# Optimization experiments

Hardware: AMD Instinct MI355X
Metric: run time of the kernel (lower is better)

The kernel has to match this reference:

```python
import jax, jax.numpy as jnp
from jax import lax

D_MODEL = 1024
BATCH = 2
SEQ = 16384
DEPTH = 2

CONV_DIM = 512
CONV_WIDTH = 3
NSA_HEADS = 8
NSA_GROUPS = 2
HEADS_PER_GROUP = NSA_HEADS // NSA_GROUPS
HEAD_DIM = 64
ROT_DIM = HEAD_DIM // 4
ROPE_THETA = 500000.0
CMP_BLOCK = 32
CMP_STRIDE = 16
CMP_HIDDEN = 256
SLC_BLOCK = 64
N_SELECT = 16
WINDOW = 512
MEM_LEN = 256
MEM_HEADS = 4
MEM_HEAD_DIM = 128
D_FF = 2816
Q_BLOCK = 128
EPS = 1e-6
NEG = -1e30
BIG = 1e30
SPLIT_SIZES = (CONV_DIM, CONV_DIM, CONV_DIM, NSA_HEADS * HEAD_DIM, 6 * NSA_GROUPS * HEAD_DIM, 3 * NSA_HEADS, MEM_HEADS * MEM_HEAD_DIM, 3 * D_MODEL)
MIX_IN = 3 * CONV_DIM + NSA_HEADS * HEAD_DIM + 6 * NSA_GROUPS * HEAD_DIM + 3 * NSA_HEADS + MEM_HEADS * MEM_HEAD_DIM + 3 * D_MODEL


def rms_norm(x, g):
    xf = x.astype(jnp.float32)
    y = xf * lax.rsqrt(jnp.mean(xf * xf, axis=-1, keepdims=True) + EPS)
    return (y * g.astype(jnp.float32)).astype(x.dtype)


def swiglu(h, w_in, w_out):
    a, b = jnp.split(h @ w_in, 2, axis=-1)
    return (jax.nn.silu(a) * b) @ w_out


def rope_tables(positions):
    inv_freq = ROPE_THETA ** (-jnp.arange(0, ROT_DIM, 2, dtype=jnp.float32) / ROT_DIM)
    ang = positions.astype(jnp.float32)[..., None] * inv_freq
    return jnp.cos(ang)[:, :, None, :], jnp.sin(ang)[:, :, None, :]


def partial_rope(t, cos, sin):
    half = ROT_DIM // 2
    t1, t2, rest = t[..., :half], t[..., half:ROT_DIM], t[..., ROT_DIM:]
    return jnp.concatenate([t1 * cos - t2 * sin, t2 * cos + t1 * sin, rest], axis=-1)


def masked_softmax(s, mask):
    s = jnp.where(mask, s.astype(jnp.float32), NEG)
    m = jnp.max(s, axis=-1, keepdims=True)
    p = jnp.where(mask, jnp.exp(s - m), 0.0)
    return p / jnp.maximum(jnp.sum(p, axis=-1, keepdims=True), 1e-30)


def short_conv(v, w):
    return lax.conv_general_dilated(v, w[:, None, :].astype(v.dtype), window_strides=(1,),
                                    padding=[(CONV_WIDTH - 1, 0)],
                                    dimension_numbers=('NWC', 'WIO', 'NWC'),
                                    feature_group_count=v.shape[-1])


def compress(t, pos_emb, w1, b1, w2):
    b, s, g, d = t.shape
    chunks = t.reshape(b, s // CMP_STRIDE, CMP_STRIDE, g, d)
    blocks = jnp.concatenate([chunks[:, :-1], chunks[:, 1:]], axis=2)
    blocks = blocks + pos_emb[None, None, :, None, :]
    flat = jnp.moveaxis(blocks, 3, 2).reshape(b, -1, g, CMP_BLOCK * d)
    return jax.nn.gelu(flat @ w1 + b1) @ w2


def cmp_to_slc_matrix(n_cmp, n_slc):
    i = jnp.arange(n_cmp)[:, None] * CMP_STRIDE
    j = jnp.arange(n_slc)[None, :] * SLC_BLOCK
    ov = jnp.minimum(i + CMP_BLOCK, j + SLC_BLOCK) - jnp.maximum(i, j)
    return jnp.maximum(ov, 0).astype(jnp.float32) / CMP_BLOCK


def nsa_attention(q, q_rot, k_cmp, v_cmp, k_slc, v_slc, k_win, v_win, gates):
    b, s, h, d = q.shape
    n_cmp = k_cmp.shape[1]
    n_slc = s // SLC_BLOCK
    top = min(N_SELECT, n_slc)
    scale = HEAD_DIM ** -0.5
    q_plain_g = q.reshape(b, s, NSA_GROUPS, HEADS_PER_GROUP, d)
    q_rot_g = q_rot.reshape(b, s, NSA_GROUPS, HEADS_PER_GROUP, d)
    kc = jnp.transpose(k_cmp, (0, 2, 1, 3))
    vc = jnp.transpose(v_cmp, (0, 2, 1, 3))
    cmp_end = jnp.arange(n_cmp) * CMP_STRIDE + CMP_BLOCK - 1
    overlap = cmp_to_slc_matrix(n_cmp, n_slc)
    ks_blocks = k_slc.reshape(b, n_slc, SLC_BLOCK, NSA_GROUPS, d).transpose(0, 3, 1, 2, 4)
    vs_blocks = v_slc.reshape(b, n_slc, SLC_BLOCK, NSA_GROUPS, d).transpose(0, 3, 1, 2, 4)
    pad = ((0, 0), (WINDOW, 0), (0, 0), (0, 0))
    kw_pad = jnp.pad(k_win, pad)
    vw_pad = jnp.pad(v_win, pad)
    bi = jnp.arange(b)[:, None, None, None]
    gi = jnp.arange(NSA_GROUPS)[None, :, None, None]
    blk = jnp.arange(n_slc)

    def block(start):
        t = start + jnp.arange(Q_BLOCK)
        qp = lax.dynamic_slice_in_dim(q_plain_g, start, Q_BLOCK, axis=1)
        qr = lax.dynamic_slice_in_dim(q_rot_g, start, Q_BLOCK, axis=1)
        s_c = jnp.einsum('bqghd,bgnd->bghqn', qp, kc) * scale
        p_c = masked_softmax(s_c, cmp_end[None, :] <= t[:, None])
        o_c = jnp.einsum('bghqn,bgnd->bqghd', p_c.astype(vc.dtype), vc)
        imp = jnp.einsum('bghqn,nj->bgqj', p_c, overlap)
        cur = (t // SLC_BLOCK)[:, None]
        forced = (blk == 0) | (blk == cur) | (blk == cur - 1)
        imp = jnp.where(blk > cur, NEG, jnp.where(forced, BIG, imp))
        _, idx = lax.top_k(imp, top)
        ks = ks_blocks[bi, gi, idx].reshape(b, NSA_GROUPS, Q_BLOCK, top * SLC_BLOCK, d)
        vs = vs_blocks[bi, gi, idx].reshape(b, NSA_GROUPS, Q_BLOCK, top * SLC_BLOCK, d)
        kpos = (idx[..., None] * SLC_BLOCK + jnp.arange(SLC_BLOCK)).reshape(b, NSA_GROUPS, Q_BLOCK, top * SLC_BLOCK)
        m_s = kpos <= t[None, None, :, None]
        s_s = jnp.einsum('bqghd,bgqld->bghql', qr, ks) * scale
        p_s = masked_softmax(s_s, m_s[:, :, None])
        o_s = jnp.einsum('bghql,bgqld->bqghd', p_s.astype(vs.dtype), vs)
        kw = lax.dynamic_slice_in_dim(kw_pad, start, WINDOW + Q_BLOCK, axis=1)
        vw = lax.dynamic_slice_in_dim(vw_pad, start, WINDOW + Q_BLOCK, axis=1)
        wpos = start - WINDOW + jnp.arange(WINDOW + Q_BLOCK)
        m_w = (wpos[None, :] >= 0) & (wpos[None, :] <= t[:, None]) & (wpos[None, :] > t[:, None] - WINDOW)
        s_w = jnp.einsum('bqghd,bkgd->bghqk', qr, kw) * scale
        p_w = masked_softmax(s_w, m_w)
        o_w = jnp.einsum('bghqk,bkgd->bqghd', p_w.astype(vw.dtype), vw)
        g = lax.dynamic_slice_in_dim(gates, start, Q_BLOCK, axis=1)
        return g[..., 0:1] * o_c + g[..., 1:2] * o_s + g[..., 2:3] * o_w

    out = lax.map(block, jnp.arange(s // Q_BLOCK) * Q_BLOCK)
    return jnp.moveaxis(out, 0, 1).reshape(b, s, h * d)


def token_mixer(h, mem, cos, sin, mem_g, w_in, conv_w, cmp_pos_k, cmp_pos_v,
                ck_w1, ck_b1, ck_w2, cv_w1, cv_b1, cv_w2,
                w_mem_kv, w_br_conv, w_br_nsa, w_br_mem, w_out):
    b, s, _ = h.shape
    points, acc = [], 0
    for n in SPLIT_SIZES[:-1]:
        acc += n
        points.append(acc)
    u, bg, cg, q, kv, nsa_g, q_mem, merge_g = jnp.split(h @ w_in, points, axis=-1)
    cos = cos.astype(h.dtype)
    sin = sin.astype(h.dtype)
    y_conv = bg * short_conv(cg * u, conv_w)
    q = q.reshape(b, s, NSA_HEADS, HEAD_DIM)
    kv = kv.reshape(b, s, 6, NSA_GROUPS, HEAD_DIM)
    k_cmp = compress(kv[:, :, 0], cmp_pos_k, ck_w1, ck_b1, ck_w2)
    v_cmp = compress(kv[:, :, 1], cmp_pos_v, cv_w1, cv_b1, cv_w2)
    k_slc = partial_rope(kv[:, :, 2], cos, sin)
    k_win = partial_rope(kv[:, :, 4], cos, sin)
    q_rot = partial_rope(q, cos, sin)
    gates = jax.nn.sigmoid(nsa_g).reshape(b, s, NSA_GROUPS, HEADS_PER_GROUP, 3)
    y_nsa = nsa_attention(q, q_rot, k_cmp, v_cmp, k_slc, kv[:, :, 3], k_win, kv[:, :, 5], gates)
    m_len = mem.shape[1]
    mkv = (rms_norm(mem, mem_g) @ w_mem_kv).reshape(b, m_len, 2, MEM_HEADS, MEM_HEAD_DIM)
    q_m = q_mem.reshape(b, s, MEM_HEADS, MEM_HEAD_DIM)
    s_m = jnp.einsum('bshd,bmhd->bhsm', q_m, mkv[:, :, 0]).astype(jnp.float32) * (MEM_HEAD_DIM ** -0.5)
    p_m = jax.nn.softmax(s_m, axis=-1)
    y_mem = jnp.einsum('bhsm,bmhd->bshd', p_m.astype(mkv.dtype), mkv[:, :, 1]).reshape(b, s, MEM_HEADS * MEM_HEAD_DIM)
    g_conv, g_nsa, g_mem = jnp.split(jax.nn.sigmoid(merge_g), 3, axis=-1)
    merged = g_conv * (y_conv @ w_br_conv) + g_nsa * (y_nsa @ w_br_nsa) + g_mem * (y_mem @ w_br_mem)
    return merged @ w_out


def setup_inputs(seed: int = 0) -> dict:
    key = jax.random.key(seed)
    keys = iter(jax.random.split(key, 40))
    L = DEPTH

    def dense(shape, fan_in):
        return jax.random.normal(next(keys), shape, jnp.float32) * fan_in ** -0.5

    def gain(shape):
        return 1.0 + 0.05 * jax.random.normal(next(keys), shape, jnp.float32)

    def small(shape, scale):
        return scale * jax.random.normal(next(keys), shape, jnp.float32)

    x = jax.random.normal(next(keys), (BATCH, SEQ, D_MODEL), jnp.float32)
    mem = jax.random.normal(next(keys), (BATCH, MEM_LEN, D_MODEL), jnp.float32)
    offset = jax.random.randint(next(keys), (BATCH, 1), 0, 4096, dtype=jnp.int32)
    positions = (jnp.arange(SEQ, dtype=jnp.int32)[None, :] + offset).astype(jnp.int32)
    return {
        'x': x,
        'mem': mem,
        'positions': positions,
        'ffn1_norm_pre': gain((L, D_MODEL)),
        'ffn1_norm_post': gain((L, D_MODEL)),
        'ffn1_w_in': dense((L, D_MODEL, 2 * D_FF), D_MODEL),
        'ffn1_w_out': dense((L, D_FF, D_MODEL), D_FF),
        'mix_norm_pre': gain((L, D_MODEL)),
        'mix_norm_post': gain((L, D_MODEL)),
        'mem_norm': gain((L, D_MODEL)),
        'w_mix_in': dense((L, D_MODEL, MIX_IN), D_MODEL),
        'conv_w': dense((L, CONV_WIDTH, CONV_DIM), CONV_WIDTH),
        'cmp_pos_k': small((L, CMP_BLOCK, HEAD_DIM), 0.1),
        'cmp_pos_v': small((L, CMP_BLOCK, HEAD_DIM), 0.1),
        'cmp_k_w1': dense((L, CMP_BLOCK * HEAD_DIM, CMP_HIDDEN), CMP_BLOCK * HEAD_DIM),
        'cmp_k_b1': small((L, CMP_HIDDEN), 0.01),
        'cmp_k_w2': dense((L, CMP_HIDDEN, HEAD_DIM), CMP_HIDDEN),
        'cmp_v_w1': dense((L, CMP_BLOCK * HEAD_DIM, CMP_HIDDEN), CMP_BLOCK * HEAD_DIM),
        'cmp_v_b1': small((L, CMP_HIDDEN), 0.01),
        'cmp_v_w2': dense((L, CMP_HIDDEN, HEAD_DIM), CMP_HIDDEN),
        'w_mem_kv': dense((L, D_MODEL, 2 * MEM_HEADS * MEM_HEAD_DIM), D_MODEL),
        'w_branch_conv': dense((L, CONV_DIM, D_MODEL), CONV_DIM),
        'w_branch_nsa': dense((L, NSA_HEADS * HEAD_DIM, D_MODEL), NSA_HEADS * HEAD_DIM),
        'w_branch_mem': dense((L, MEM_HEADS * MEM_HEAD_DIM, D_MODEL), MEM_HEADS * MEM_HEAD_DIM),
        'w_mix_out': dense((L, D_MODEL, D_MODEL), D_MODEL),
        'ffn2_norm_pre': gain((L, D_MODEL)),
        'ffn2_norm_post': gain((L, D_MODEL)),
        'ffn2_w_in': dense((L, D_MODEL, 2 * D_FF), D_MODEL),
        'ffn2_w_out': dense((L, D_FF, D_MODEL), D_FF),
    }


def reference(x, mem, positions, ffn1_norm_pre, ffn1_norm_post, ffn1_w_in, ffn1_w_out,
              mix_norm_pre, mix_norm_post, mem_norm, w_mix_in, conv_w,
              cmp_pos_k, cmp_pos_v, cmp_k_w1, cmp_k_b1, cmp_k_w2, cmp_v_w1, cmp_v_b1, cmp_v_w2,
              w_mem_kv, w_branch_conv, w_branch_nsa, w_branch_mem, w_mix_out,
              ffn2_norm_pre, ffn2_norm_post, ffn2_w_in, ffn2_w_out):
    cos, sin = rope_tables(positions)
    for l in range(DEPTH):
# ... rest of the reference not shown
```

## Files before the change

### kernel.hip

```cpp
#include <hip/hip_runtime.h>
#include <hip/hip_cooperative_groups.h>
#include <cstdio>
#include <cstdint>
namespace cg = cooperative_groups;

#define LAS __attribute__((address_space(3)))
typedef unsigned short bf16_t;
typedef short bf16x8 __attribute__((ext_vector_type(8)));
typedef float f32x4 __attribute__((ext_vector_type(4)));
typedef float f32x16 __attribute__((ext_vector_type(16)));
typedef unsigned u32x4 __attribute__((ext_vector_type(4)));
typedef unsigned u32x2 __attribute__((ext_vector_type(2)));

constexpr int NBATCH = 2, S_ = 16384, T_ = NBATCH * S_, DM = 1024, FF = 2816, PP = 3584, GP = 3072, YP = 1536;
constexpr int NWAVES = 8;
constexpr float EPS = 1e-6f;
constexpr int PC_Q = 1536, PC_KV = 2048, PC_QM = 2816, PC_NG = 3328;

constexpr size_t MiB = 1u << 20;
constexpr size_t WS_W1IN = 0, WS_W1OUT = 11 * MiB, WS_WMIX = WS_W1OUT + 11 * MiB / 2, WS_WG = WS_WMIX + 7 * MiB, WS_WBR = WS_WG + 6 * MiB, WS_WOUT = WS_WBR + 3 * MiB,
                 WS_W2IN = WS_WOUT + 2 * MiB, WS_W2OUT = WS_W2IN + 11 * MiB, WS_WC1 = WS_W2OUT + 11 * MiB / 2  , WS_WMKV = WS_WC1 + 2 * MiB,
                 WS_MEMN = WS_WMKV + 2 * MiB, WS_MKV = WS_MEMN + 1 * MiB, WS_CB = WS_MKV + 1 * MiB  , WS_CBP = WS_CB + 8192  , WS_BAR = WS_CB + 8192 + 131072  ;
static_assert(WS_CB == 57 * MiB, "ws map");
constexpr size_t WS_ROPE = 58 * MiB, WS_MEMK = 60 * MiB, WS_MEMV = WS_MEMK + MiB / 2, WS_KCMP = 61 * MiB, WS_VCMP = WS_KCMP + MiB / 2, WS_CMPH = 62 * MiB,
// ... 538 lines not shown
template <int MODE> __device__ __forceinline__ void flash_run(const bf16x8* kb, const bf16x8* vb, const bf16x8 (&q)[4], int nsteps, const LAS unsigned* list, int base, int t, int t0, int qi, int hi, float& m, float& l, f32x16 (&O)[2]) {
    if (nsteps <= 0) return;
    bf16x8 kA[4], vA[4], kB[4], vB[4], kC[4], vC[4]; int x0A, x0B, x0C, vmA, vmB, vmC; unsigned spA, spB, spC;
#define FR_LOAD(S, KF, VF, X0, SP, VM) do { int tile_; const int sn_ = ((S) < nsteps) ? (S) : nsteps - 1; flash_desc<MODE>(sn_, list, base, t, t0, qi, hi, tile_, X0, SP, VM); \
        flash_load(kb + (size_t)tile_ * 256, vb + (size_t)tile_ * 256, KF, VF); } while (0)
    FR_LOAD(0, kA, vA, x0A, spA, vmA); FR_LOAD(1, kB, vB, x0B, spB, vmB);
#pragma unroll 1
    for (int s = 0; s < nsteps; s += 3) {
        FR_LOAD(s + 2, kC, vC, x0C, spC, vmC); flash_compute(vmA != 0, kA, vA, q, x0A, spA, m, l, O); if (s + 1 >= nsteps) break;
        FR_LOAD(s + 3, kA, vA, x0A, spA, vmA); flash_compute(vmB != 0, kB, vB, q, x0B, spB, m, l, O); if (s + 2 >= nsteps) break;
        FR_LOAD(s + 4, kB, vB, x0B, spB, vmB); flash_compute(vmC != 0, kC, vC, q, x0C, spC, m, l, O);
    }
#undef FR_LOAD
}

typedef float f32x4v __attribute__((ext_vector_type(4)));
__device__ __forceinline__ f32x4v mfma16(bf16x8 a, bf16x8 b, f32x4v c) { return __builtin_amdgcn_mfma_f32_16x16x32_bf16(a, b, c, 0, 0, 0); }
__device__ __forceinline__ float xq_max(float v) { const auto r = __builtin_amdgcn_permlane16_swap(__float_as_uint(v), __float_as_uint(v), false, false); return xhalf_max(fmaxf(__uint_as_float(r[0]), __uint_as_float(r[1]))); }
__device__ __forceinline__ float xq_sum(float v) { const auto r = __builtin_amdgcn_permlane16_swap(__float_as_uint(v), __float_as_uint(v), false, false); return xhalf_sum(__uint_as_float(r[0]) + __uint_as_float(r[1])); }
__device__ __forceinline__ void flash16_load(const bf16x8* kp, const bf16x8* vp, bf16x8 (&kf)[4], bf16x8 (&vf)[4]) {
#pragma unroll
    for (int s = 0; s < 4; ++s) kf[s] = kp[s * 64];
#pragma unroll
    for (int s = 0; s < 4; ++s) vf[s] = vp[s * 64];
    __builtin_amdgcn_sched_barrier(0);
}
__device__ __forceinline__ void flash16_compute(bool domask, const bf16x8 (&kf)[4], const bf16x8 (&vf)[4], const bf16x8 (&q)[2], int x0, unsigned span, float& m, float& l, f32x4v (&O)[4]) {
    f32x4v s0 = {0.f, 0.f, 0.f, 0.f}, s1 = {0.f, 0.f, 0.f, 0.f};
    s0 = mfma16(kf[0], q[0], s0); s1 = mfma16(kf[2], q[0], s1);
    s0 = mfma16(kf[1], q[1], s0); s1 = mfma16(kf[3], q[1], s1);
    float sc[8] = {s0[0], s0[1], s0[2], s0[3], s1[0], s1[1], s1[2], s1[3]};
    if (domask) {
#pragma unroll
        for (int j = 0; j < 8; ++j) sc[j] = ((unsigned)(x0 + j) <= span) ? sc[j] : -1e30f;
    }
    float mx = fmaxf(fmaxf(fmaxf(sc[0], sc[1]), fmaxf(sc[2], sc[3])), fmaxf(fmaxf(sc[4], sc[5]), fmaxf(sc[6], sc[7])));
    mx = xq_max(mx);
    const float mn = fmaxf(m, mx);
    if (__ballot(mn > m) != 0ull) {
        const float alpha = ex2(m - mn); l *= alpha;
#pragma unroll
        for (int dt = 0; dt < 4; ++dt) O[dt] = O[dt] * alpha;
    }
    m = mn;
    const float msub = (mn < -1e29f) ? 0.f : mn;
    float p[8], ps = 0.f;
#pragma unroll
    for (int j = 0; j < 8; ++j) { p[j] = ex2(sc[j] - msub); ps += p[j]; }
    l += ps;
    const bf16x8 pb = pack_p(p);
#pragma unroll
    for (int dt = 0; dt < 4; ++dt) O[dt] = mfma16(vf[dt], pb, O[dt]);
}
__device__ __forceinline__ void flash16_desc(int s, const LAS unsigned* list, int t, int tmin, int qi4, int fq, int& grp, int& x0, unsigned& span, int& vm) {
    const unsigned e = (unsigned)__builtin_amdgcn_readfirstlane((int)list[s >> 1]);
    grp = 2 * (int)(e & 0xffffu) + (s & 1);
    const bool my = ((e >> 16) >> qi4) & 1u; const int up = my ? (t - 32 * grp) : -1;
    x0 = up < 0 ? 64 : 8 * fq; span = up < 0 ? 0u : (unsigned)up;
    vm = (32 * grp + 31 <= tmin && (e >> 16) == 0xFu) ? 0 : 1;
}
__device__ __forceinline__ void flash16_run(const bf16x8* kb, const bf16x8* vb, const bf16x8 (&q)[2], int nsteps, const LAS unsigned* list, int t, int tmin, int qi4, int fq, float& m, float& l, f32x4v (&O)[4]) {
    if (nsteps <= 0) return;
    bf16x8 kA[4], vA[4], kB[4], vB[4], kC[4], vC[4]; int x0A, x0B, x0C, vmA, vmB, vmC; unsigned spA, spB, spC;
#define F16_LOAD(S, KF, VF, X0, SP, VM) do { int grp_; const int sn_ = ((S) < nsteps) ? (S) : nsteps - 1; flash16_desc(sn_, list, t, tmin, qi4, fq, grp_, X0, SP, VM); \
        flash16_load(kb + (size_t)grp_ * 256, vb + (size_t)grp_ * 256, KF, VF); } while (0)
    F16_LOAD(0, kA, vA, x0A, spA, vmA); F16_LOAD(1, kB, vB, x0B, spB, vmB);
#pragma unroll 1
    for (int s = 0; s < nsteps; s += 3) {
        F16_LOAD(s + 2, kC, vC, x0C, spC, vmC); flash16_compute(vmA != 0, kA, vA, q, x0A, spA, m, l, O); if (s + 1 >= nsteps) break;
        F16_LOAD(s + 3, kA, vA, x0A, spA, vmA); flash16_compute(vmB != 0, kB, vB, q, x0B, spB, m, l, O); if (s + 2 >= nsteps) break;
        F16_LOAD(s + 4, kB, vB, x0B, spB, vmB); flash16_compute(vmC != 0, kC, vC, q, x0C, spC, m, l, O);
    }
#undef F16_LOAD
}

__device__ __forceinline__ unsigned wave_max_u32(unsigned v) {
#pragma unroll
    for (int o = 1; o < 16; o <<= 1) { const unsigned t = (unsigned)__shfl_xor((int)v, o); v = v > t ? v : t; }
    { const auto r = __builtin_amdgcn_permlane16_swap(v, v, false, false); v = r[0] > r[1] ? r[0] : r[1]; }
    { const auto r = __builtin_amdgcn_permlane32_swap(v, v, false, false); v = r[0] > r[1] ? r[0] : r[1]; }
    return v;
}

__device__ __forceinline__ void nsa_tile(const Ctx& C, int b, int g, int t0) {
    const bf16_t* P = (const bf16_t*)(C.ws + WS_R1); bf16_t* Y = (bf16_t*)(C.ws + WS_Y);
    int lane_ = C.lane; asm volatile("" : "+v"(lane_));
    const int lane = lane_, r = lane & 31, hi = lane >> 5, qi = r >> 2, h = r & 3, head = g * 4 + h, bg = b * 2 + g;
    const int t = t0 + qi; const size_t tok = (size_t)b * S_ + t;
    LAS float* imp = (LAS float*)(C.lds + C.wave * 16640);
    LAS float* ost = (LAS float*)(C.lds + C.wave * 16640 + 8448) + lane;
    const float QS = 0.18033688011112042f;
    bf16x8 qf[4], qr[4];
    {
        const bf16_t* qp = P + tok * PP + PC_Q + head * 64;
#pragma unroll
        for (int s = 0; s < 4; ++s) qf[s] = scale_q(*(const u32x4*)(qp + 16 * s + 8 * hi), QS);
        const u32x4 mv4 = *(const u32x4*)(qp + 8 * hi), pv4 = *(const u32x4*)(qp + 8 * (hi ^ 1));
        const float* rt = (const float*)(C.ws + WS_ROPE) + tok * 16;
        const f32x4 ca = *(const f32x4*)rt, cb2 = *(const f32x4*)(rt + 4), sa = *(const f32x4*)(rt + 8), sb = *(const f32x4*)(rt + 12);
        const float cs[8] = {ca.x, ca.y, ca.z, ca.w, cb2.x, cb2.y, cb2.z, cb2.w}, sn[8] = {sa.x, sa.y, sa.z, sa.w, sb.x, sb.y, sb.z, sb.w};
        const float mv[8] = {bf_lo(mv4.x), bf_hi(mv4.x), bf_lo(mv4.y), bf_hi(mv4.y), bf_lo(mv4.z), bf_hi(mv4.z), bf_lo(mv4.w), bf_hi(mv4.w)};
        const float pp[8] = {bf_lo(pv4.x), bf_hi(pv4.x), bf_lo(pv4.y), bf_hi(pv4.y), bf_lo(pv4.z), bf_hi(pv4.z), bf_lo(pv4.w), bf_hi(pv4.w)};
        const float sg = hi ? 1.f : -1.f; float o[8];
#pragma unroll
        for (int e = 0; e < 8; ++e) o[e] = (mv[e] * cs[e] + sg * pp[e] * sn[e]) * QS;
        qr[0] = pack_p(o); qr[1] = qf[1]; qr[2] = qf[2]; qr[3] = qf[3];
    }
    const bf16_t* gp = P + tok * PP + PC_NG + head * 3;
    const float gc = sigm(bf1(gp[0])), gs = sigm(bf1(gp[1])), gw = sigm(bf1(gp[2]));

    const int cur = t0 >> 6;
    {
        const int nvq = (t >= 31) ? ((t - 31) >> 4) + 1 : 0;
        const int tl = t0 + 7, nvmax = (tl >= 31) ? ((tl - 31) >> 4) + 1 : 0, ntile = (nvmax + 31) >> 5;
        const bf16x8* kb = (const bf16x8*)(C.ws + WS_KCMP) + (size_t)bg * 32 * 4 * 64 + lane;
        const bf16x8* vb = (const bf16x8*)(C.ws + WS_VCMP) + (size_t)bg * 64 * 2 * 64 + lane;
        float m1 = -1e30f, l1 = 0.f;
#define CMP_P1(KF, KT) do { \
            f32x16 sc; _Pragma("unroll") for (int i = 0; i < 16; ++i) sc[i] = 0.f; \
            _Pragma("unroll") for (int s = 0; s < 4; ++s) sc = mfma32(KF[s], qf[s], sc); \
            const int up = nvq - 1 - 32 * (KT); const int x0 = up < 0 ? 64 : 8 * hi; const unsigned span = up < 0 ? 0u : (unsigned)up; \
            float mx = -1e30f; bool ok[16]; \
            _Pragma("unroll") for (int i = 0; i < 16; ++i) { ok[i] = (unsigned)(x0 + i + (i >= 8 ? 8 : 0)) <= span; sc[i] = ok[i] ? sc[i] : -1e30f; mx = fmaxf(mx, sc[i]); } \
            mx = xhalf_max(mx); \
            const float mn = fmaxf(m1, mx); float ps = 0.f; \
            _Pragma("unroll") for (int i = 0; i < 16; ++i) ps += ok[i] ? ex2(sc[i] - mn) : 0.f; \
            l1 = l1 * ex2(m1 - mn) + ps; m1 = mn; } while (0)
        if (ntile > 0) {
            bf16x8 kA[4], kB[4];
#pragma unroll
            for (int s = 0; s < 4; ++s) kA[s] = kb[s * 64];
#pragma unroll 1
            for (int kt = 0; kt < ntile; kt += 2) {
                { const int kn = (kt + 1 < ntile) ? kt + 1 : ntile - 1;
#pragma unroll
                  for (int s = 0; s < 4; ++s) kB[s] = kb[kn * 256 + s * 64]; }
                __builtin_amdgcn_sched_barrier(0);
                CMP_P1(kA, kt);
                if (kt + 1 >= ntile) break;
                { const int kn = (kt + 2 < ntile) ? kt + 2 : ntile - 1;
#pragma unroll
                  for (int s = 0; s < 4; ++s) kA[s] = kb[kn * 256 + s * 64]; }
                __builtin_amdgcn_sched_barrier(0);
                CMP_P1(kB, kt + 1);
            }
        }
#undef CMP_P1
        l1 = xhalf_sum(l1);
        const float inv = 1.f / fmaxf(l1, 1e-30f);
        for (int e = lane; e < 8 * 264; e += 64) imp[e] = 0.f;
        LDS_WAIT();
        f32x16 O[2];
#pragma unroll
        for (int i = 0; i < 16; ++i) { O[0][i] = 0.f; O[1][i] = 0.f; }
#define CMP_P2(KF, VF, KT) do { \
            f32x16 sc; _Pragma("unroll") for (int i = 0; i < 16; ++i) sc[i] = 0.f; \
            _Pragma("unroll") for (int s = 0; s < 4; ++s) sc = mfma32(KF[s], qf[s], sc); \
            const int up = nvq - 1 - 32 * (KT); const int x0 = up < 0 ? 64 : 8 * hi; const unsigned span = up < 0 ? 0u : (unsigned)up; \
            float p[16]; \
// ... 22 lines not shown
#pragma unroll
                  for (int s = 0; s < 4; ++s) vA[s] = vb[kt * 256 + s * 64]; }
                __builtin_amdgcn_sched_barrier(0);
                CMP_P2(kA, vA, kt);
                if (kt + 1 >= ntile) break;
                { const int kn = (kt + 2 < ntile) ? kt + 2 : ntile - 1;
#pragma unroll
                  for (int s = 0; s < 4; ++s) kA[s] = kb[kn * 256 + s * 64];
#pragma unroll
                  for (int s = 0; s < 4; ++s) vA[s] = vb[(kt + 1) * 256 + s * 64]; }
                __builtin_amdgcn_sched_barrier(0);
                CMP_P2(kB, vA, kt + 1);
            }
        }
#undef CMP_P2
#pragma unroll
        for (int i = 0; i < 16; ++i) { ost[i * 64] = gc * O[0][i]; ost[(16 + i) * 64] = gc * O[1][i]; }
        LDS_WAIT();
    }

    unsigned bmv[4];
    if (cur <= 15) {
#pragma unroll
        for (int c = 0; c < 4; ++c) bmv[c] = (lane + 64 * c <= cur) ? 0xFFu : 0u;
    } else {
        unsigned key[8][4];
#pragma unroll
        for (int q2 = 0; q2 < 8; ++q2)
#pragma unroll
            for (int c = 0; c < 4; ++c) { const int j = lane + 64 * c; const bool cand = (j >= 1) && (j < cur - 1); const float v = imp[q2 * 264 + j];
                key[q2][c] = cand ? ((__float_as_uint(v) & 0xFFFFFF00u) | (unsigned)(255 - j)) : 0u; }
#pragma unroll
        for (int c = 0; c < 4; ++c) bmv[c] = 0u;
#pragma unroll 1
        for (int round = 0; round < 13; ++round) {
#pragma unroll
            for (int q2 = 0; q2 < 8; ++q2) {
                unsigned mx = key[q2][0]; mx = mx > key[q2][1] ? mx : key[q2][1]; mx = mx > key[q2][2] ? mx : key[q2][2]; mx = mx > key[q2][3] ? mx : key[q2][3];
                const unsigned w = wave_max_u32(mx);
#pragma unroll
                for (int c = 0; c < 4; ++c) { const bool win = (key[q2][c] == w) && (w != 0u); key[q2][c] = win ? 0u : key[q2][c]; bmv[c] |= win ? (1u << q2) : 0u; }
            }
        }
#pragma unroll
        for (int c = 0; c < 4; ++c) { const int j = lane + 64 * c; if (j == 0 || j == cur || j == cur - 1) bmv[c] = 0xFFu; }
    }

    {
        LAS unsigned* list = (LAS unsigned*)imp;
        LAS float* ostb = (LAS float*)(C.lds + C.wave * 16640 + 8448);
        const int q16 = lane & 15, fq = lane >> 4, qi4 = q16 >> 2, head4 = g * 4 + (q16 & 3);
        const bf16x8* kb = (const bf16x8*)(C.ws + WS_KSLC) + (size_t)bg * 512 * 256 + lane;
        const bf16x8* vb = (const bf16x8*)(C.ws + WS_VSLC) + (size_t)bg * 512 * 256 + lane;
#pragma unroll 1
        for (int sub = 0; sub < 2; ++sub) {
            int nblk = 0;
#pragma unroll
            for (int c = 0; c < 4; ++c) {
                const unsigned nib = (bmv[c] >> (4 * sub)) & 0xFu;
                const unsigned long long mk = __ballot(nib != 0u);
                const int pos = nblk + (int)__builtin_amdgcn_mbcnt_hi((unsigned)(mk >> 32), __builtin_amdgcn_mbcnt_lo((unsigned)mk, 0u));
                if (nib != 0u) list[pos] = (unsigned)(lane + 64 * c) | (nib << 16);
                nblk += __builtin_popcountll(mk);
            }
            LDS_WAIT();
            const int tmin = t0 + 4 * sub, t4 = tmin + qi4; const size_t tok4 = (size_t)b * S_ + t4;
            bf16x8 q16f[2];
            {
                const bf16_t* qp = P + tok4 * PP + PC_Q + head4 * 64;
                q16f[1] = scale_q(*(const u32x4*)(qp + 32 + 8 * fq), QS);
                const u32x4 mv4 = *(const u32x4*)(qp + 8 * fq), pv4 = *(const u32x4*)(qp + 8 * ((fq ^ 1) & 1));
                const float* rt = (const float*)(C.ws + WS_ROPE) + tok4 * 16;
                const f32x4 ca = *(const f32x4*)rt, cb2 = *(const f32x4*)(rt + 4), sa = *(const f32x4*)(rt + 8), sb = *(const f32x4*)(rt + 12);
                const float cs[8] = {ca.x, ca.y, ca.z, ca.w, cb2.x, cb2.y, cb2.z, cb2.w}, sn[8] = {sa.x, sa.y, sa.z, sa.w, sb.x, sb.y, sb.z, sb.w};
                const float mv[8] = {bf_lo(mv4.x), bf_hi(mv4.x), bf_lo(mv4.y), bf_hi(mv4.y), bf_lo(mv4.z), bf_hi(mv4.z), bf_lo(mv4.w), bf_hi(mv4.w)};
                const float pp[8] = {bf_lo(pv4.x), bf_hi(pv4.x), bf_lo(pv4.y), bf_hi(pv4.y), bf_lo(pv4.z), bf_hi(pv4.z), bf_lo(pv4.w), bf_hi(pv4.w)};
                const bool roped = fq < 2; const float sg = (fq == 0) ? -1.f : 1.f; float o[8];
#pragma unroll
                for (int e = 0; e < 8; ++e) o[e] = (roped ? (mv[e] * cs[e] + sg * pp[e] * sn[e]) : mv[e]) * QS;
                q16f[0] = pack_p(o);
            }
            const float gs4 = sigm(bf1(P[tok4 * PP + PC_NG + head4 * 3 + 1]));
            float m = -1e30f, l = 0.f; f32x4v O[4];
#pragma unroll
            for (int dt = 0; dt < 4; ++dt) O[dt] = (f32x4v){0.f, 0.f, 0.f, 0.f};
            flash16_run(kb, vb, q16f, 2 * nblk, list, t4, tmin, qi4, fq, m, l, O);
            l = xq_sum(l);
            const float sc = gs4 / fmaxf(l, 1e-30f);
#pragma unroll
            for (int dt = 0; dt < 4; ++dt)
#pragma unroll
                for (int i = 0; i < 4; ++i) { LAS float* op = ostb + ((dt >> 1) * 16 + 4 * (2 * (dt & 1) + (fq >> 1)) + i) * 64 + 16 * sub + q16 + 32 * (fq & 1); *op += sc * O[dt][i]; }
            LDS_WAIT();
        }
    }
    {
        const bf16x8* kb = (const bf16x8*)(C.ws + WS_KWIN) + (size_t)bg * 512 * 4 * 64 + lane;
        const bf16x8* vb = (const bf16x8*)(C.ws + WS_VWIN) + (size_t)bg * 1024 * 2 * 64 + lane;
        float m = -1e30f, l = 0.f; f32x16 O[2];
#pragma unroll
        for (int i = 0; i < 16; ++i) { O[0][i] = 0.f; O[1][i] = 0.f; }
        const int tlo = (t0 - 511 > 0 ? t0 - 511 : 0) >> 5, thi = (t0 + 7) >> 5;
        flash_run<1>(kb, vb, qr, thi - tlo + 1, (const LAS unsigned*)imp, tlo, t, t0, qi, hi, m, l, O);
        l = xhalf_sum(l);
        const float sc = gw / fmaxf(l, 1e-30f);
        bf16_t* yp = Y + tok * YP + 512 + head * 64 + 4 * hi;
#pragma unroll
        for (int dt = 0; dt < 2; ++dt)
#pragma unroll
            for (int ig = 0; ig < 4; ++ig) { float o4[4];
#pragma unroll
                for (int e = 0; e < 4; ++e) o4[e] = ost[(dt * 16 + 4 * ig + e) * 64] + sc * O[dt][4 * ig + e];
                u32x2 w; w.x = cvt_pk_bf16(o4[0], o4[1]); w.y = cvt_pk_bf16(o4[2], o4[3]); *(u32x2*)(yp + 32 * dt + 8 * ig) = w; }
        LDS_WAIT();
    }
}

__device__ __forceinline__ void mem_tile(const Ctx& C, int b, int hm, int t0) {
    const bf16_t* P = (const bf16_t*)(C.ws + WS_R1); bf16_t* Y = (bf16_t*)(C.ws + WS_Y);
    const int lane = C.lane, r = lane & 31, hi = lane >> 5;
    const size_t tok = (size_t)b * S_ + t0 + r;
    const float QS = 0.12751743082459868f;
    bf16x8 q[8];
    const bf16_t* qp = P + tok * PP + PC_QM + hm * 128;
#pragma unroll
    for (int s = 0; s < 8; ++s) q[s] = scale_q(*(const u32x4*)(qp + 16 * s + 8 * hi), QS);
    const bf16x8* kb = (const bf16x8*)(C.ws + WS_MEMK) + (size_t)(b * 4 + hm) * 8 * 8 * 64 + lane;
    const bf16x8* vb = (const bf16x8*)(C.ws + WS_MEMV) + (size_t)(b * 4 + hm) * 16 * 4 * 64 + lane;
    float m = -1e30f, l = 0.f; f32x16 O[4];
#pragma unroll
    for (int i = 0; i < 16; ++i) { O[0][i] = 0.f; O[1][i] = 0.f; O[2][i] = 0.f; O[3][i] = 0.f; }
#define MEM_STEP(KF, VF) do { \
        f32x16 sc; _Pragma("unroll") for (int i = 0; i < 16; ++i) sc[i] = 0.f; \
        _Pragma("unroll") for (int s = 0; s < 8; ++s) sc = mfma32(KF[s], q[s], sc); \
        float mx = -1e30f; _Pragma("unroll") for (int i = 0; i < 16; ++i) mx = fmaxf(mx, sc[i]); \
        mx = xhalf_max(mx); \
        const float mn = fmaxf(m, mx), alpha = ex2(m - mn); m = mn; \
        float p[16], ps = 0.f; _Pragma("unroll") for (int i = 0; i < 16; ++i) { p[i] = ex2(sc[i] - mn); ps += p[i]; } \
        l = l * alpha + ps; \
        _Pragma("unroll") for (int i = 0; i < 16; ++i) { O[0][i] *= alpha; O[1][i] *= alpha; O[2][i] *= alpha; O[3][i] *= alpha; } \
        const bf16x8 pb0 = pack_p(p), pb1 = pack_p(p + 8); \
        _Pragma("unroll") for (int dt = 0; dt < 4; ++dt) { O[dt] = mfma32(VF[dt], pb0, O[dt]); O[dt] = mfma32(VF[4 + dt], pb1, O[dt]); } } while (0)
    {
        bf16x8 kA[8], vv[8];
#pragma unroll 1
        for (int kt = 0; kt < 8; ++kt) {
#pragma unroll
            for (int s = 0; s < 8; ++s) kA[s] = kb[kt * 512 + s * 64];
#pragma unroll
            for (int s = 0; s < 8; ++s) vv[s] = vb[kt * 512 + s * 64];
            __builtin_amdgcn_sched_barrier(0);
            MEM_STEP(kA, vv);
        }
    }
#undef MEM_STEP
    l = xhalf_sum(l);
    const float inv = 1.f / l;
    bf16_t* yp = Y + tok * YP + 1024 + hm * 128 + 4 * hi;
#pragma unroll
    for (int dt = 0; dt < 4; ++dt)
#pragma unroll
        for (int ig = 0; ig < 4; ++ig) { u32x2 w; w.x = cvt_pk_bf16(O[dt][4 * ig] * inv, O[dt][4 * ig + 1] * inv); w.y = cvt_pk_bf16(O[dt][4 * ig + 2] * inv, O[dt][4 * ig + 3] * inv); *(u32x2*)(yp + 32 * dt + 8 * ig) = w; }
}

__device__ __forceinline__ void attention_phase(const Ctx& C) {
    const int bxx = C.gw / NWAVES; const bool xmode = (C.G & 7) == 0;
    const int x = bxx & 7, rank = xmode ? (bxx >> 3) * NWAVES + C.wave : C.gw, nrank = xmode ? (C.G >> 3) * NWAVES : C.NGW, nitem = xmode ? 1536 : 12288;
    for (int i = rank; i < nitem; i += nrank) {
        int nsa_n, mem_e;
        if (xmode) { nsa_n = (i < 1024) ? (x >> 1) * 2048 + 2 * i + (x & 1) : -1; mem_e = x * 512 + (i - 1024); }
        else { if (i < 8192) { const int k = i >> 11, w = i & 2047; nsa_n = k * 2048 + ((k & 1) ? 2047 - w : w); } else nsa_n = -1; mem_e = i - 8192; }
        if (nsa_n >= 0) { const int k = nsa_n >> 11; nsa_tile(C, k >> 1, k & 1, (nsa_n & 2047) * 8); }
        else { const int bh = mem_e >> 9; mem_tile(C, bh >> 2, bh & 3, (mem_e & 511) * 32); }
// ... 24 lines not shown
        __builtin_amdgcn_s_sleep(1);
        if ((++sp & 255u) == 0u) { if (xb_ld(&bar[XB_TMO])) break; if (sp > XB_SPIN_CAP) { atomicAdd(&bar[XB_TMO], 1u); break; } }
    }
    nloc = mine > 0u ? mine : 1u; nx = cnt > 0u ? cnt : 1u;
}
__device__ __forceinline__ void xcd_barrier(unsigned* bar, volatile LAS unsigned* st, bool tid0) {
    asm volatile("s_waitcnt vmcnt(0)" ::: "memory");
    __syncthreads();
    if (tid0) {
        __builtin_amdgcn_s_waitcnt(0);
        const unsigned x = xb_xcc_id();
        unsigned nloc = st[0], nx = st[1];
        if (nloc == 0u) { xcd_barrier_complete(bar, x, nloc, nx); st[0] = nloc; st[1] = nx; }
        const unsigned old = xb_add(&bar[XB_XSUB(x)], 1u);
        const unsigned gen = old / nloc;
        if (old + 1u == (gen + 1u) * nloc) {
            __builtin_amdgcn_fence(__ATOMIC_RELEASE, "agent");
            asm volatile("s_waitcnt vmcnt(0)" ::: "memory");
            const unsigned og = xb_add(&bar[XB_TOP], 1u);
            const unsigned tg = og / nx;
            if (og + 1u == (tg + 1u) * nx) xb_add(&bar[XB_TOPGEN], 1u);
            else XB_SPIN(xb_ld(&bar[XB_TOPGEN]) == tg, bar);
            __builtin_amdgcn_fence(__ATOMIC_ACQUIRE, "agent");
            xb_add(&bar[XB_XGEN(x)], 1u);
            asm volatile("s_waitcnt vmcnt(0)" ::: "memory");
        } else {
            XB_SPIN(xb_ld(&bar[XB_XGEN(x)]) == gen, bar);
            __builtin_amdgcn_fence(__ATOMIC_ACQUIRE, "agent");
            asm volatile("s_waitcnt vmcnt(0)" ::: "memory");
        }
    }
    __syncthreads();
}

constexpr int LDS_BYTES = 147456, XB_LDS_OFF = 147456 - 64;
constexpr int NPHASE = 1 + 2 * 14;

__global__ void __launch_bounds__(NWAVES * 64, 2) fwd_kernel(Args args) {
    extern __shared__ __attribute__((aligned(16))) unsigned char lds_raw[];
    cg::grid_group grid = cg::this_grid();
    if (args.ph_lo == 0x7fffffff) grid.sync();
    const int wave0 = __builtin_amdgcn_readfirstlane((int)threadIdx.x >> 6);
    {
        volatile LAS unsigned* st = (volatile LAS unsigned*)(lds_raw + XB_LDS_OFF);
        if (threadIdx.x == 0) { st[0] = 0u; st[1] = 0u; (void)xb_add((unsigned*)(args.ws + WS_BAR) + XB_XCNT(xb_xcc_id()), 1u); }
        __syncthreads();
    }
#define PHASE_BEGIN { \
        unsigned char* ws0_ = args.ws; asm volatile("" : "+s"(ws0_)); gu8* ws = (gu8*)ws0_;     \
        int tid_; asm volatile("v_mbcnt_lo_u32_b32 %0, -1, 0\n\tv_mbcnt_hi_u32_b32 %0, -1, %0" : "=v"(tid_)); tid_ += wave0 * 64; \
        Ctx C; C.a = &args; C.ws = ws; C.lds = (LAS unsigned char*)lds_raw; C.tid = tid_; C.lane = tid_ & 63; C.wave = __builtin_amdgcn_readfirstlane(tid_ >> 6); \
        int bx = blockIdx.x; asm volatile("" : "+s"(bx)); C.G = gridDim.x; C.gw = bx * NWAVES + C.wave; C.NGW = C.G * NWAVES; \
        bf16_t* const H = (bf16_t*)(ws + WS_H); bf16_t* const R1 = (bf16_t*)(ws + WS_R1); bf16_t* const Y = (bf16_t*)(ws + WS_Y); (void)H; (void)R1; (void)Y; (void)bx;
#define PHASE_END   xcd_barrier((unsigned*)(ws + WS_BAR), (volatile LAS unsigned*)(lds_raw + XB_LDS_OFF), tid_ == 0); }
#define PHASE_END_CG grid.sync(); }

    PHASE_BEGIN
        convert_layer(C, 0);
        rope_table(C);
        prenorm_rows(C, (const float*)args.in[0], (const float*)args.in[3], H);
    PHASE_END

#pragma unroll 1
    for (int l = 0; l < 2; ++l) {
        PHASE_BEGIN
            { pg8::GemmDesc g{(const char*)H, (const char*)(ws + WS_W1IN), DM, DM, 128, 128, 16}; pg8::StdOrder S; S.init(T_, 2 * FF, C.G, bx, DM, DM);
              pg8::Epi<1> E{R1, FF, nullptr, nullptr}; pg8::gemm_phase(C.lds, C.tid, g, S, E); }
        PHASE_END
        PHASE_BEGIN
            { pg8::GemmDesc g{(const char*)R1, (const char*)(ws + WS_W1OUT), FF, FF, 128, 128, 44}; pg8::StdOrder S; S.init(T_, DM, C.G, bx, FF, FF);
              pg8::Epi<0> E{H, DM, nullptr, nullptr}; pg8::gemm_phase(C.lds, C.tid, g, S, E); }
        PHASE_END
        PHASE_BEGIN
            if (bx < 8) {
                { pg8::GemmDesc g{(const char*)(ws + WS_MEMN), (const char*)(ws + WS_WMKV), DM, DM, 128, 128, 16}; pg8::StdOrder S; S.init(512, DM, C.G, bx, DM, DM);
              pg8::Epi<0> E{(bf16_t*)(ws + WS_MKV), DM, nullptr, nullptr}; pg8::gemm_phase(C.lds, C.tid, g, S, E); }
            } else {
                norm_phase(C, C.gw - 8 * NWAVES, C.NGW - 8 * NWAVES, l == 0 ? (const float*)args.in[0] : args.out, args.out, H, H, INF(4, l, DM), INF(7, l, DM), 0.5f);
            }
            cb_reduce(C, l);
        PHASE_END
        PHASE_BEGIN
            { pg8::GemmDesc g{(const char*)H, (const char*)(ws + WS_WMIX), DM, DM, 128, 128, 16}; pg8::StdOrder S; S.init(T_, PP, C.G, bx, DM, DM);
              pg8::Epi<0> E{R1, PP, nullptr, nullptr}; pg8::gemm_phase(C.lds, C.tid, g, S, E); }
        PHASE_END
        PHASE_BEGIN
            if (bx < 32) {
                pg8::GemmDesc g{(const char*)R1, (const char*)(ws + WS_WC1), 16 * PP, 2048, PP * 2, 128, 32}; pg8::CmpOrder S{bx};
                pg8::Epi<4> E{(bf16_t*)(ws + WS_CMPH), 256, nullptr, (const float*)(ws + WS_CB) + l * 512}; pg8::gemm_phase(C.lds, C.tid, g, S, E);
            } else {
                prep_items(C, l, C.gw - 32 * NWAVES, C.NGW - 32 * NWAVES);
                memkv_ops(C, C.gw - 32 * NWAVES, C.NGW - 32 * NWAVES);
            }
        PHASE_END
        PHASE_BEGIN
            cmp_stage2(C, l);
        PHASE_END
        PHASE_BEGIN
            attention_phase(C);
        PHASE_END
        PHASE_BEGIN
            { pg8::GemmDesc g{(const char*)H, (const char*)(ws + WS_WG), DM, DM, 128, 128, 16}; pg8::StdOrder S; S.init(T_, GP, C.G, bx, DM, DM);
              pg8::Epi<2> E{R1, GP, nullptr, nullptr}; pg8::gemm_phase(C.lds, C.tid, g, S, E); }
        PHASE_END
        PHASE_BEGIN
            { pg8::GemmDesc g{(const char*)Y, (const char*)(ws + WS_WBR), YP, YP, 128, 128, 8}; pg8::MergeOrder S; S.init(T_, DM, C.G, bx, YP, YP);
              pg8::Epi<3> E{H, DM, R1, nullptr}; pg8::gemm_phase(C.lds, C.tid, g, S, E); }
// ... 45 lines not shown
```

Baseline: 6.180 ms.

## Merge two selected-attention sub-passes into one shared K/V block walk

The selected-block attention previously ran two separate passes (one per group of four query tokens), each building its own block list and reloading the selected K/V blocks. Now a single merged list carries both nibble masks and each loaded K/V block feeds two online-softmax accumulators, roughly halving K/V loads and list-building. The window-branch rotated query is computed later, just before use, to shorten its register lifetime. In exchange more state stays live (two O accumulators and two query sets), which raises register pressure. Smaller edits recompute the lane id in the phase barrier and in mem_tile.

```diff
diff --git a/kernel.hip b/kernel.hip
--- a/kernel.hip
+++ b/kernel.hip
@@ -614,26 +614,28 @@
 #pragma unroll
     for (int dt = 0; dt < 4; ++dt) O[dt] = mfma16(vf[dt], pb, O[dt]);
 }
-__device__ __forceinline__ void flash16_desc(int s, const LAS unsigned* list, int t, int tmin, int qi4, int fq, int& grp, int& x0, unsigned& span, int& vm) {
+__device__ __forceinline__ unsigned flash16_entry(int s, const LAS unsigned* list) {
     const unsigned e = (unsigned)__builtin_amdgcn_readfirstlane((int)list[s >> 1]);
-    grp = 2 * (int)(e & 0xffffu) + (s & 1);
-    const bool my = ((e >> 16) >> qi4) & 1u; const int up = my ? (t - 32 * grp) : -1;
-    x0 = up < 0 ? 64 : 8 * fq; span = up < 0 ? 0u : (unsigned)up;
-    vm = (32 * grp + 31 <= tmin && (e >> 16) == 0xFu) ? 0 : 1;
-}
-__device__ __forceinline__ void flash16_run(const bf16x8* kb, const bf16x8* vb, const bf16x8 (&q)[2], int nsteps, const LAS unsigned* list, int t, int tmin, int qi4, int fq, float& m, float& l, f32x4v (&O)[4]) {
+    return (e & 0xffff0000u) | (2u * (e & 0xffffu) + (unsigned)(s & 1));
+}
+__device__ __forceinline__ void flash16_run(const bf16x8* kb, const bf16x8* vb, const bf16x8 (&qa)[2], const bf16x8 (&qb)[2], int nsteps, const LAS unsigned* list, int tq, int t0, int qi4, int fq,
+                                            float& ma, float& la, f32x4v (&Oa)[4], float& mb, float& lb, f32x4v (&Ob)[4]) {
     if (nsteps <= 0) return;
-    bf16x8 kA[4], vA[4], kB[4], vB[4], kC[4], vC[4]; int x0A, x0B, x0C, vmA, vmB, vmC; unsigned spA, spB, spC;
-#define F16_LOAD(S, KF, VF, X0, SP, VM) do { int grp_; const int sn_ = ((S) < nsteps) ? (S) : nsteps - 1; flash16_desc(sn_, list, t, tmin, qi4, fq, grp_, X0, SP, VM); \
-        flash16_load(kb + (size_t)grp_ * 256, vb + (size_t)grp_ * 256, KF, VF); } while (0)
-    F16_LOAD(0, kA, vA, x0A, spA, vmA); F16_LOAD(1, kB, vB, x0B, spB, vmB);
+    bf16x8 kA[4], vA[4], kB[4], vB[4], kC[4], vC[4]; unsigned eA, eB, eC;
+#define F16_LOAD(S, KF, VF, E) do { const int sn_ = ((S) < nsteps) ? (S) : nsteps - 1; E = flash16_entry(sn_, list); const size_t go_ = (size_t)(E & 0xffffu) * 256; \
+        flash16_load(kb + go_, vb + go_, KF, VF); } while (0)
+#define F16_COMP(KF, VF, E) do { const int grp_ = (int)(E & 0xffffu); const unsigned na_ = (E >> 16) & 0xFu, nb_ = E >> 20; const bool past_ = 32 * grp_ + 31 <= t0; \
+        if (na_) { const int up_ = ((na_ >> qi4) & 1u) ? (tq - 32 * grp_) : -1; flash16_compute(!(past_ && na_ == 0xFu), KF, VF, qa, up_ < 0 ? 64 : 8 * fq, up_ < 0 ? 0u : (unsigned)up_, ma, la, Oa); } \
+        if (nb_) { const int up_ = ((nb_ >> qi4) & 1u) ? (tq + 4 - 32 * grp_) : -1; flash16_compute(!(past_ && nb_ == 0xFu), KF, VF, qb, up_ < 0 ? 64 : 8 * fq, up_ < 0 ? 0u : (unsigned)up_, mb, lb, Ob); } } while (0)
+    F16_LOAD(0, kA, vA, eA); F16_LOAD(1, kB, vB, eB);
 #pragma unroll 1
     for (int s = 0; s < nsteps; s += 3) {
-        F16_LOAD(s + 2, kC, vC, x0C, spC, vmC); flash16_compute(vmA != 0, kA, vA, q, x0A, spA, m, l, O); if (s + 1 >= nsteps) break;
-        F16_LOAD(s + 3, kA, vA, x0A, spA, vmA); flash16_compute(vmB != 0, kB, vB, q, x0B, spB, m, l, O); if (s + 2 >= nsteps) break;
-        F16_LOAD(s + 4, kB, vB, x0B, spB, vmB); flash16_compute(vmC != 0, kC, vC, q, x0C, spC, m, l, O);
+        F16_LOAD(s + 2, kC, vC, eC); F16_COMP(kA, vA, eA); if (s + 1 >= nsteps) break;
+        F16_LOAD(s + 3, kA, vA, eA); F16_COMP(kB, vB, eB); if (s + 2 >= nsteps) break;
+        F16_LOAD(s + 4, kB, vB, eB); F16_COMP(kC, vC, eC);
     }
 #undef F16_LOAD
+#undef F16_COMP
 }
 
 __device__ __forceinline__ unsigned wave_max_u32(unsigned v) {
@@ -652,21 +654,11 @@
     LAS float* imp = (LAS float*)(C.lds + C.wave * 16640);
     LAS float* ost = (LAS float*)(C.lds + C.wave * 16640 + 8448) + lane;
     const float QS = 0.18033688011112042f;
-    bf16x8 qf[4], qr[4];
+    bf16x8 qf[4];
     {
         const bf16_t* qp = P + tok * PP + PC_Q + head * 64;
 #pragma unroll
         for (int s = 0; s < 4; ++s) qf[s] = scale_q(*(const u32x4*)(qp + 16 * s + 8 * hi), QS);
-        const u32x4 mv4 = *(const u32x4*)(qp + 8 * hi), pv4 = *(const u32x4*)(qp + 8 * (hi ^ 1));
-        const float* rt = (const float*)(C.ws + WS_ROPE) + tok * 16;
-        const f32x4 ca = *(const f32x4*)rt, cb2 = *(const f32x4*)(rt + 4), sa = *(const f32x4*)(rt + 8), sb = *(const f32x4*)(rt + 12);
-        const float cs[8] = {ca.x, ca.y, ca.z, ca.w, cb2.x, cb2.y, cb2.z, cb2.w}, sn[8] = {sa.x, sa.y, sa.z, sa.w, sb.x, sb.y, sb.z, sb.w};
-        const float mv[8] = {bf_lo(mv4.x), bf_hi(mv4.x), bf_lo(mv4.y), bf_hi(mv4.y), bf_lo(mv4.z), bf_hi(mv4.z), bf_lo(mv4.w), bf_hi(mv4.w)};
-        const float pp[8] = {bf_lo(pv4.x), bf_hi(pv4.x), bf_lo(pv4.y), bf_hi(pv4.y), bf_lo(pv4.z), bf_hi(pv4.z), bf_lo(pv4.w), bf_hi(pv4.w)};
-        const float sg = hi ? 1.f : -1.f; float o[8];
-#pragma unroll
-        for (int e = 0; e < 8; ++e) o[e] = (mv[e] * cs[e] + sg * pp[e] * sn[e]) * QS;
-        qr[0] = pack_p(o); qr[1] = qf[1]; qr[2] = qf[2]; qr[3] = qf[3];
     }
     const bf16_t* gp = P + tok * PP + PC_NG + head * 3;
     const float gc = sigm(bf1(gp[0])), gs = sigm(bf1(gp[1])), gw = sigm(bf1(gp[2]));
@@ -795,49 +787,63 @@
         const int q16 = lane & 15, fq = lane >> 4, qi4 = q16 >> 2, head4 = g * 4 + (q16 & 3);
         const bf16x8* kb = (const bf16x8*)(C.ws + WS_KSLC) + (size_t)bg * 512 * 256 + lane;
         const bf16x8* vb = (const bf16x8*)(C.ws + WS_VSLC) + (size_t)bg * 512 * 256 + lane;
-#pragma unroll 1
+        int nblk = 0;
+#pragma unroll
+        for (int c = 0; c < 4; ++c) {
+            const unsigned long long mk = __ballot(bmv[c] != 0u);
+            const int pos = nblk + (int)__builtin_amdgcn_mbcnt_hi((unsigned)(mk >> 32), __builtin_amdgcn_mbcnt_lo((unsigned)mk, 0u));
+            if (bmv[c] != 0u) list[pos] = (unsigned)(lane + 64 * c) | (bmv[c] << 16);
+            nblk += __builtin_popcountll(mk);
+        }
+        LDS_WAIT();
+        const int tq = t0 + qi4;
+        bf16x8 q16f[2][2]; float gs4[2];
+#pragma unroll
         for (int sub = 0; sub < 2; ++sub) {
-            int nblk = 0;
-#pragma unroll
-            for (int c = 0; c < 4; ++c) {
-                const unsigned nib = (bmv[c] >> (4 * sub)) & 0xFu;
-                const unsigned long long mk = __ballot(nib != 0u);
-                const int pos = nblk + (int)__builtin_amdgcn_mbcnt_hi((unsigned)(mk >> 32), __builtin_amdgcn_mbcnt_lo((unsigned)mk, 0u));
-                if (nib != 0u) list[pos] = (unsigned)(lane + 64 * c) | (nib << 16);
-                nblk += __builtin_popcountll(mk);
-            }
-            LDS_WAIT();
-            const int tmin = t0 + 4 * sub, t4 = tmin + qi4; const size_t tok4 = (size_t)b * S_ + t4;
-            bf16x8 q16f[2];
-            {
-                const bf16_t* qp = P + tok4 * PP + PC_Q + head4 * 64;
-                q16f[1] = scale_q(*(const u32x4*)(qp + 32 + 8 * fq), QS);
-                const u32x4 mv4 = *(const u32x4*)(qp + 8 * fq), pv4 = *(const u32x4*)(qp + 8 * ((fq ^ 1) & 1));
-                const float* rt = (const float*)(C.ws + WS_ROPE) + tok4 * 16;
-                const f32x4 ca = *(const f32x4*)rt, cb2 = *(const f32x4*)(rt + 4), sa = *(const f32x4*)(rt + 8), sb = *(const f32x4*)(rt + 12);
-                const float cs[8] = {ca.x, ca.y, ca.z, ca.w, cb2.x, cb2.y, cb2.z, cb2.w}, sn[8] = {sa.x, sa.y, sa.z, sa.w, sb.x, sb.y, sb.z, sb.w};
-                const float mv[8] = {bf_lo(mv4.x), bf_hi(mv4.x), bf_lo(mv4.y), bf_hi(mv4.y), bf_lo(mv4.z), bf_hi(mv4.z), bf_lo(mv4.w), bf_hi(mv4.w)};
-                const float pp[8] = {bf_lo(pv4.x), bf_hi(pv4.x), bf_lo(pv4.y), bf_hi(pv4.y), bf_lo(pv4.z), bf_hi(pv4.z), bf_lo(pv4.w), bf_hi(pv4.w)};
-                const bool roped = fq < 2; const float sg = (fq == 0) ? -1.f : 1.f; float o[8];
-#pragma unroll
-                for (int e = 0; e < 8; ++e) o[e] = (roped ? (mv[e] * cs[e] + sg * pp[e] * sn[e]) : mv[e]) * QS;
-                q16f[0] = pack_p(o);
-            }
-            const float gs4 = sigm(bf1(P[tok4 * PP + PC_NG + head4 * 3 + 1]));
-            float m = -1e30f, l = 0.f; f32x4v O[4];
-#pragma unroll
-            for (int dt = 0; dt < 4; ++dt) O[dt] = (f32x4v){0.f, 0.f, 0.f, 0.f};
-            flash16_run(kb, vb, q16f, 2 * nblk, list, t4, tmin, qi4, fq, m, l, O);
-            l = xq_sum(l);
-            const float sc = gs4 / fmaxf(l, 1e-30f);
-#pragma unroll
-            for (int dt = 0; dt < 4; ++dt)
-#pragma unroll
-                for (int i = 0; i < 4; ++i) { LAS float* op = ostb + ((dt >> 1) * 16 + 4 * (2 * (dt & 1) + (fq >> 1)) + i) * 64 + 16 * sub + q16 + 32 * (fq & 1); *op += sc * O[dt][i]; }
-            LDS_WAIT();
-        }
+            const size_t tok4 = (size_t)b * S_ + tq + 4 * sub;
+            const bf16_t* qp = P + tok4 * PP + PC_Q + head4 * 64;
+            q16f[sub][1] = scale_q(*(const u32x4*)(qp + 32 + 8 * fq), QS);
+            const u32x4 mv4 = *(const u32x4*)(qp + 8 * fq), pv4 = *(const u32x4*)(qp + 8 * ((fq ^ 1) & 1));
+            const float* rt = (const float*)(C.ws + WS_ROPE) + tok4 * 16;
+            const f32x4 ca = *(const f32x4*)rt, cb2 = *(const f32x4*)(rt + 4), sa = *(const f32x4*)(rt + 8), sb = *(const f32x4*)(rt + 12);
+            const float cs[8] = {ca.x, ca.y, ca.z, ca.w, cb2.x, cb2.y, cb2.z, cb2.w}, sn[8] = {sa.x, sa.y, sa.z, sa.w, sb.x, sb.y, sb.z, sb.w};
+            const float mv[8] = {bf_lo(mv4.x), bf_hi(mv4.x), bf_lo(mv4.y), bf_hi(mv4.y), bf_lo(mv4.z), bf_hi(mv4.z), bf_lo(mv4.w), bf_hi(mv4.w)};
+            const float pp[8] = {bf_lo(pv4.x), bf_hi(pv4.x), bf_lo(pv4.y), bf_hi(pv4.y), bf_lo(pv4.z), bf_hi(pv4.z), bf_lo(pv4.w), bf_hi(pv4.w)};
+            const bool roped = fq < 2; const float sg = (fq == 0) ? -1.f : 1.f; float o[8];
+#pragma unroll
+            for (int e = 0; e < 8; ++e) o[e] = (roped ? (mv[e] * cs[e] + sg * pp[e] * sn[e]) : mv[e]) * QS;
+            q16f[sub][0] = pack_p(o);
+            gs4[sub] = sigm(bf1(P[tok4 * PP + PC_NG + head4 * 3 + 1]));
+        }
+        float ma = -1e30f, la = 0.f, mb = -1e30f, lb = 0.f; f32x4v Oa[4], Ob[4];
+#pragma unroll
+        for (int dt = 0; dt < 4; ++dt) { Oa[dt] = (f32x4v){0.f, 0.f, 0.f, 0.f}; Ob[dt] = (f32x4v){0.f, 0.f, 0.f, 0.f}; }
+        flash16_run(kb, vb, q16f[0], q16f[1], 2 * nblk, list, tq, t0, qi4, fq, ma, la, Oa, mb, lb, Ob);
+        la = xq_sum(la); lb = xq_sum(lb);
+        const float sca = gs4[0] / fmaxf(la, 1e-30f), scb = gs4[1] / fmaxf(lb, 1e-30f);
+#pragma unroll
+        for (int dt = 0; dt < 4; ++dt)
+#pragma unroll
+            for (int i = 0; i < 4; ++i) { LAS float* op = ostb + ((dt >> 1) * 16 + 4 * (2 * (dt & 1) + (fq >> 1)) + i) * 64 + q16 + 32 * (fq & 1); op[0] += sca * Oa[dt][i]; op[16] += scb * Ob[dt][i]; }
+        LDS_WAIT();
     }
     {
+        bf16x8 qr[4];
+        {
+            const bf16_t* qp = P + tok * PP + PC_Q + head * 64;
+#pragma unroll
+            for (int s = 1; s < 4; ++s) qr[s] = scale_q(*(const u32x4*)(qp + 16 * s + 8 * hi), QS);
+            const u32x4 mv4 = *(const u32x4*)(qp + 8 * hi), pv4 = *(const u32x4*)(qp + 8 * (hi ^ 1));
+            const float* rt = (const float*)(C.ws + WS_ROPE) + tok * 16;
+            const f32x4 ca = *(const f32x4*)rt, cb2 = *(const f32x4*)(rt + 4), sa = *(const f32x4*)(rt + 8), sb = *(const f32x4*)(rt + 12);
+            const float cs[8] = {ca.x, ca.y, ca.z, ca.w, cb2.x, cb2.y, cb2.z, cb2.w}, sn[8] = {sa.x, sa.y, sa.z, sa.w, sb.x, sb.y, sb.z, sb.w};
+            const float mv[8] = {bf_lo(mv4.x), bf_hi(mv4.x), bf_lo(mv4.y), bf_hi(mv4.y), bf_lo(mv4.z), bf_hi(mv4.z), bf_lo(mv4.w), bf_hi(mv4.w)};
+            const float pp[8] = {bf_lo(pv4.x), bf_hi(pv4.x), bf_lo(pv4.y), bf_hi(pv4.y), bf_lo(pv4.z), bf_hi(pv4.z), bf_lo(pv4.w), bf_hi(pv4.w)};
+            const float sg = hi ? 1.f : -1.f; float o[8];
+#pragma unroll
+            for (int e = 0; e < 8; ++e) o[e] = (mv[e] * cs[e] + sg * pp[e] * sn[e]) * QS;
+            qr[0] = pack_p(o);
+        }
         const bf16x8* kb = (const bf16x8*)(C.ws + WS_KWIN) + (size_t)bg * 512 * 4 * 64 + lane;
         const bf16x8* vb = (const bf16x8*)(C.ws + WS_VWIN) + (size_t)bg * 1024 * 2 * 64 + lane;
         float m = -1e30f, l = 0.f; f32x16 O[2];
@@ -861,7 +867,8 @@
 
 __device__ __forceinline__ void mem_tile(const Ctx& C, int b, int hm, int t0) {
     const bf16_t* P = (const bf16_t*)(C.ws + WS_R1); bf16_t* Y = (bf16_t*)(C.ws + WS_Y);
-    const int lane = C.lane, r = lane & 31, hi = lane >> 5;
+    int lane_ = C.lane; asm volatile("" : "+v"(lane_));
+    const int lane = lane_, r = lane & 31, hi = lane >> 5;
     const size_t tok = (size_t)b * S_ + t0 + r;
     const float QS = 0.12751743082459868f;
     bf16x8 q[8];
@@ -992,7 +999,8 @@
         Ctx C; C.a = &args; C.ws = ws; C.lds = (LAS unsigned char*)lds_raw; C.tid = tid_; C.lane = tid_ & 63; C.wave = __builtin_amdgcn_readfirstlane(tid_ >> 6); \
         int bx = blockIdx.x; asm volatile("" : "+s"(bx)); C.G = gridDim.x; C.gw = bx * NWAVES + C.wave; C.NGW = C.G * NWAVES; \
         bf16_t* const H = (bf16_t*)(ws + WS_H); bf16_t* const R1 = (bf16_t*)(ws + WS_R1); bf16_t* const Y = (bf16_t*)(ws + WS_Y); (void)H; (void)R1; (void)Y; (void)bx;
-#define PHASE_END   xcd_barrier((unsigned*)(ws + WS_BAR), (volatile LAS unsigned*)(lds_raw + XB_LDS_OFF), tid_ == 0); }
+#define PHASE_END   { int ln_; asm volatile("v_mbcnt_lo_u32_b32 %0, -1, 0\n\tv_mbcnt_hi_u32_b32 %0, -1, %0" : "=v"(ln_));   \
+        xcd_barrier((unsigned*)(ws + WS_BAR), (volatile LAS unsigned*)(lds_raw + XB_LDS_OFF), (wave0 == 0) && (ln_ == 0)); } }
 #define PHASE_END_CG grid.sync(); }
 
     PHASE_BEGIN
```

Result: no change. 6.147 ms (-0.5%).
